# Optimization experiments

Measured on AMD Instinct MI355X. Metric: run time of the kernel, lower is better.

## Reference

```python
"""Hybrid decoder trunk: DEPTH layers, each = pre-RMSNorm -> one combined input projection whose columns are
partitioned among three parallel causal token mixers (MLA, chunked GLA, FoX) plus the branch gates ->
per-branch D_MODEL-wide projections merged by per-channel sigmoid gates -> one output projection -> residual;
then pre-RMSNorm -> SwiGLU FFN -> residual.

Inputs:  x (BATCH, SEQ, D_MODEL) float32, positions (BATCH, SEQ) int32, per-layer weights stacked on a leading DEPTH axis.
Output:  (BATCH, SEQ, D_MODEL).
"""
import jax, jax.numpy as jnp
from jax import lax
import numpy as np

D_MODEL = 2048
BATCH = 1
SEQ = 8192
DEPTH = 4

BRANCH_WIDTH = D_MODEL // 2
N_BRANCH = 3
MLA_NOPE = 128
MLA_ROPE = 64
MLA_V = 128
MLA_HEADS = BRANCH_WIDTH // MLA_V
MLA_Q_RANK = 512
MLA_KV_RANK = 512
ROPE_THETA = 10000.0
GLA_HEADS = 4
GLA_DV = BRANCH_WIDTH // GLA_HEADS
GLA_DK = GLA_DV // 2
GLA_GATE_RANK = 16
GLA_TAU = 16.0
GLA_CHUNK = 64
FOX_DH = 128
FOX_HEADS = BRANCH_WIDTH // FOX_DH
FORGET_BIAS_INIT = 3.0
FFN_HIDDEN = ((8 * D_MODEL + 3 * 256 - 1) // (3 * 256)) * 256
Q_BLOCK = 128
EPS = 1e-6
NEG_INF = -1e30

SPLIT_SIZES = (
    MLA_Q_RANK,
    MLA_KV_RANK,
    MLA_ROPE,
    GLA_HEADS * GLA_DK,
    GLA_HEADS * GLA_DK,
    GLA_HEADS * GLA_DV,
    GLA_GATE_RANK,
    GLA_HEADS * GLA_DV,
    FOX_HEADS * FOX_DH,
    FOX_HEADS * FOX_DH,
    FOX_HEADS * FOX_DH,
    FOX_HEADS,
    N_BRANCH * D_MODEL,
)
D_IN = sum(SPLIT_SIZES)
SPLIT_IDX = tuple(int(v) for v in np.cumsum(SPLIT_SIZES)[:-1])


def rms_norm(x, g):
    xf = x.astype(jnp.float32)
    y = xf * lax.rsqrt(jnp.mean(xf * xf, axis=-1, keepdims=True) + EPS)
    return (y * g.astype(jnp.float32)).astype(x.dtype)


def rope(x, pos):
    half = x.shape[-1] // 2
    inv = ROPE_THETA ** (-jnp.arange(half, dtype=jnp.float32) / half)
    ang = pos.astype(jnp.float32)[:, :, None] * inv
    cos = jnp.cos(ang)[:, :, None, :]
    sin = jnp.sin(ang)[:, :, None, :]
    x1 = x[..., :half].astype(jnp.float32)
    x2 = x[..., half:].astype(jnp.float32)
    return jnp.concatenate([x1 * cos - x2 * sin, x2 * cos + x1 * sin], axis=-1).astype(x.dtype)


def block_causal_attention(q, k, v, scale, log_f_cum=None):
    """Causal softmax attention swept over 128-query blocks.
    q,k: [B,S,H,dk]; v: [B,S,H,dv]; log_f_cum: [B,S,H] inclusive cumsum of log forget gates or None.
    With log_f_cum, logit[t,s] += F[t] - F[s] = sum_{s<j<=t} log f[j]."""
    B, S, H, dk = q.shape
    nb = S // Q_BLOCK
    q_blocks = q.reshape(B, nb, Q_BLOCK, H, dk).swapaxes(0, 1)
    key_pos = jnp.arange(S)
    use_forget = log_f_cum is not None
    if use_forget:
        f_keys = log_f_cum.astype(jnp.float32).swapaxes(1, 2)
        f_blocks = log_f_cum.astype(jnp.float32).reshape(B, nb, Q_BLOCK, H).swapaxes(0, 1)
        xs = (jnp.arange(nb), q_blocks, f_blocks)
    else:
        xs = (jnp.arange(nb), q_blocks)

    def one_block(args):
        i, q_blk = args[0], args[1]
        s = jnp.einsum('bqhd,bkhd->bhqk', q_blk, k, preferred_element_type=jnp.float32) * scale
        if use_forget:
            s = s + args[2].swapaxes(1, 2)[..., None] - f_keys[:, :, None, :]
        q_pos = i * Q_BLOCK + jnp.arange(Q_BLOCK)
        s = jnp.where(key_pos[None, :] <= q_pos[:, None], s, NEG_INF)
        p = jax.nn.softmax(s, axis=-1).astype(v.dtype)
        return jnp.einsum('bhqk,bkhd->bqhd', p, v)

    out = lax.map(one_block, xs)
    return out.swapaxes(0, 1).reshape(B, S, H, v.shape[-1])


def gla_chunked(q, k, v, log_a):
    """Gated linear attention, S_t = diag(a_t) S_{t-1} + k_t^T v_t, o_t = q_t S_t, in chunks of GLA_CHUNK.
    q,k,log_a: [B,S,H,dk]; v: [B,S,H,dv]. Returns [B,S,H,dv] float32."""
    B, S, H, dk = q.shape
    dv = v.shape[-1]
    C = GLA_CHUNK
    n = S // C

    def to_chunks(t):
        return t.astype(jnp.float32).reshape(B, n, C, H, t.shape[-1]).transpose(1, 0, 3, 2, 4)

    qc, kc, vc, ac = to_chunks(q), to_chunks(k), to_chunks(v), to_chunks(log_a)
    causal = jnp.tril(jnp.ones((C, C), dtype=bool))[:, :, None]

    def step(state, inp):
        qi, ki, vi, ai = inp
        b = jnp.cumsum(ai, axis=-2)
        diff = b[:, :, :, None, :] - b[:, :, None, :, :]
        decay = jnp.exp(jnp.where(causal, diff, -jnp.inf))
        attn = jnp.einsum('bhid,bhjd,bhijd->bhij', qi, ki, decay)
        o = (jnp.einsum('bhij,bhjv->bhiv', attn, vi)
             + jnp.einsum('bhid,bhdv->bhiv', qi * jnp.exp(b), state))
        b_last = b[:, :, -1:, :]
        new_state = (jnp.exp(b_last[:, :, 0, :])[..., None] * state
                     + jnp.einsum('bhjd,bhjv->bhdv', ki * jnp.exp(b_last - b), vi))
        return new_state, o

    init = jnp.zeros((B, H, dk, dv), jnp.float32)
    _, o = lax.scan(step, init, (qc, kc, vc, ac))
    return o.transpose(1, 0, 3, 2, 4).reshape(B, S, H, dv)


def hybrid_layer(x, pos, g_mix, w_in, g_cq, w_uq, g_ckv, w_ukv, g_mla_q, g_mla_k,
                 w_a2, b_a, g_gla_o, g_fox_q, g_fox_k, b_f, w_branch, w_out,
                 g_ffn, w_gu, w_down):
    B, S, _ = x.shape
    h = rms_norm(x, g_mix)
    proj = h @ w_in
    (cq, ckv, kr, gq, gk, gv, ga, gr, fq, fk, fv, fl, gates) = jnp.split(proj, SPLIT_IDX, axis=-1)

    q_a = (rms_norm(cq, g_cq) @ w_uq).reshape(B, S, MLA_HEADS, MLA_NOPE + MLA_ROPE)
    kv_a = (rms_norm(ckv, g_ckv) @ w_ukv).reshape(B, S, MLA_HEADS, MLA_NOPE + MLA_V)
    k_nope, v_a = kv_a[..., :MLA_NOPE], kv_a[..., MLA_NOPE:]
    k_a = jnp.concatenate([k_nope, jnp.broadcast_to(kr[:, :, None, :], (B, S, MLA_HEADS, MLA_ROPE))], axis=-1)
    q_a = rms_norm(q_a, g_mla_q)
    k_a = rms_norm(k_a, g_mla_k)
    q_a = jnp.concatenate([q_a[..., :MLA_NOPE], rope(q_a[..., MLA_NOPE:], pos)], axis=-1)
    k_a = jnp.concatenate([k_a[..., :MLA_NOPE], rope(k_a[..., MLA_NOPE:], pos)], axis=-1)
    o_a = block_causal_attention(q_a, k_a, v_a, (MLA_NOPE + MLA_ROPE) ** -0.5)

    q_b = gq.reshape(B, S, GLA_HEADS, GLA_DK) * (GLA_DK ** -0.5)
    k_b = gk.reshape(B, S, GLA_HEADS, GLA_DK)
    v_b = gv.reshape(B, S, GLA_HEADS, GLA_DV)
    log_a = (jax.nn.log_sigmoid((ga @ w_a2 + b_a).astype(jnp.float32)) / GLA_TAU).reshape(B, S, GLA_HEADS, GLA_DK)
    o_b = gla_chunked(q_b, k_b, v_b, log_a).astype(x.dtype)
    o_b = rms_norm(o_b, g_gla_o) * jax.nn.silu(gr.reshape(B, S, GLA_HEADS, GLA_DV))

    q_c = rms_norm(fq.reshape(B, S, FOX_HEADS, FOX_DH), g_fox_q)
    k_c = rms_norm(fk.reshape(B, S, FOX_HEADS, FOX_DH), g_fox_k)
    v_c = fv.reshape(B, S, FOX_HEADS, FOX_DH)
    log_f_cum = jnp.cumsum(jax.nn.log_sigmoid((fl + b_f).astype(jnp.float32)), axis=1)
    o_c = block_causal_attention(q_c, k_c, v_c, FOX_DH ** -0.5, log_f_cum)

    branches = jnp.stack([o_a.reshape(B, S, BRANCH_WIDTH), o_b.reshape(B, S, BRANCH_WIDTH),
                          o_c.reshape(B, S, BRANCH_WIDTH)], axis=2)
    y = jnp.einsum('bsnc,ncd->bsnd', branches, w_branch)
    g = jax.nn.sigmoid(gates.reshape(B, S, N_BRANCH, D_MODEL))
    merged = jnp.einsum('bsnd,bsnd->bsd', y, g)
    x = x + merged @ w_out

    h2 = rms_norm(x, g_ffn)
    gate, up = jnp.split(h2 @ w_gu, 2, axis=-1)
    return x + (jax.nn.silu(gate) * up) @ w_down


def setup_inputs(seed: int = 0) -> dict:
    key = jax.random.key(seed)
    ks = jax.random.split(key, 24)
    f32 = jnp.float32

    def w(k, shape, fan_in):
        return jax.random.normal(k, shape, f32) * (fan_in ** -0.5)

    def gain(k, shape):
        return 1.0 + 0.02 * jax.random.normal(k, shape, f32)

    L = DEPTH
    x = jax.random.normal(ks[0], (BATCH, SEQ, D_MODEL), f32)
    offset = jax.random.randint(ks[1], (BATCH, 1), 0, SEQ, dtype=jnp.int32)
    positions = (jnp.arange(SEQ, dtype=jnp.int32)[None, :] + offset).astype(jnp.int32)
    return {
        "x": x,
        "positions": positions,
        "g_mix": gain(ks[2], (L, D_MODEL)),
        "w_in": w(ks[3], (L, D_MODEL, D_IN), D_MODEL),
        "g_cq": gain(ks[4], (L, MLA_Q_RANK)),
        "w_uq": w(ks[5], (L, MLA_Q_RANK, MLA_HEADS * (MLA_NOPE + MLA_ROPE)), MLA_Q_RANK),
        "g_ckv": gain(ks[6], (L, MLA_KV_RANK)),
        "w_ukv": w(ks[7], (L, MLA_KV_RANK, MLA_HEADS * (MLA_NOPE + MLA_V)), MLA_KV_RANK),
        "g_mla_q": gain(ks[8], (L, MLA_NOPE + MLA_ROPE)),
        "g_mla_k": gain(ks[9], (L, MLA_NOPE + MLA_ROPE)),
        "w_a2": w(ks[10], (L, GLA_GATE_RANK, GLA_HEADS * GLA_DK), GLA_GATE_RANK),
        "b_a": 0.1 * jax.random.normal(ks[11], (L, GLA_HEADS * GLA_DK), f32),
        "g_gla_o": gain(ks[12], (L, GLA_DV)),
        "g_fox_q": gain(ks[13], (L, FOX_DH)),
        "g_fox_k": gain(ks[14], (L, FOX_DH)),
        "b_f": FORGET_BIAS_INIT + 0.1 * jax.random.normal(ks[15], (L, FOX_HEADS), f32),
        "w_branch": w(ks[16], (L, N_BRANCH, BRANCH_WIDTH, D_MODEL), BRANCH_WIDTH),
        "w_out": w(ks[17], (L, D_MODEL, D_MODEL), D_MODEL),
        "g_ffn": gain(ks[18], (L, D_MODEL)),
        "w_gu": w(ks[19], (L, D_MODEL, 2 * FFN_HIDDEN), D_MODEL),
        "w_down": w(ks[20], (L, FFN_HIDDEN, D_MODEL), FFN_HIDDEN),
    }


def reference(x, positions, g_mix, w_in, g_cq, w_uq, g_ckv, w_ukv, g_mla_q, g_mla_k,
              w_a2, b_a, g_gla_o, g_fox_q, g_fox_k, b_f, w_branch, w_out,
              g_ffn, w_gu, w_down):
    h = x
    for l in range(DEPTH):
        h = hybrid_layer(h, positions, g_mix[l], w_in[l], g_cq[l], w_uq[l], g_ckv[l], w_ukv[l],
                         g_mla_q[l], g_mla_k[l], w_a2[l], b_a[l], g_gla_o[l], g_fox_q[l],
                         g_fox_k[l], b_f[l], w_branch[l], w_out[l], g_ffn[l], w_gu[l], w_down[l])
    return h
```

## Files before the change

kernel.hip:

```cpp
#include <hip/hip_runtime.h>
#include <cstdio>
#include <cstdint>

constexpr int S = 8192, DM = 2048, DEPTH = 4;
constexpr int D_IN = 13400, FFH = 5632;
constexpr int C_CQ = 0, C_CKV = 512, C_KR = 1024, C_GQ = 1088, C_GK = 1600, C_GV = 2112, C_GA = 3136, C_GR = 3152,
              C_FQ = 4176, C_FK = 5200, C_FV = 6224, C_FL = 7248, C_GATES = 7256;
constexpr float EPS = 1e-6f;
#define MK_WSTRIDE 149946368ull
constexpr int NP_G = 13568;


namespace pg8 {
#define PG8_LAS __attribute__((address_space(3)))
typedef unsigned short bf16_t;
typedef short bf16x8 __attribute__((ext_vector_type(8)));
typedef float f32x4 __attribute__((ext_vector_type(4)));
typedef unsigned u32x4 __attribute__((ext_vector_type(4)));
constexpr int BM = 256, BK = 64, HALF = 128, HTB = HALF * BK * 2  , STAGE_BYTES = 8 * HTB, NXCD = 8, WGM = 8;

__host__ __device__ __forceinline__ int lds_byte(int r, int c) { const int st = (r >> 4) * 2 + (c >> 5), rr = r & 15, cc = c & 31, ob = rr * 64 + cc * 2; return st * 1024 + (ob ^ (((ob >> 9) & 1) << 5)); }
__host__ __device__ __forceinline__ void stage_rc(int b, int& R, int& C) { const int st = b / 1024, sb = b % 1024, swz = sb ^ (((sb >> 9) & 1) << 5); R = (st >> 1) * 16 + swz / 64; C = (st & 1) * 32 + (swz % 64) / 2; }
__host__ __device__ __forceinline__ int perm32(int rho) { const int n = rho >> 4, i = rho & 15; return 8 * (i >> 2) + 4 * n + (i & 3); }

// ... 500 lines not shown
    __device__ __forceinline__ void operator()(const f32x4 (&acc)[2][2][4][2], const Unit& u, int wr, int wc, int fr, int fq) const {
        const int row0 = u.pm * 256 + wr * 64 + fr, col0 = u.pn * 128 + wc * 32 + 8 * fq;
#pragma unroll
        for (int ai = 0; ai < 2; ++ai)
#pragma unroll
            for (int m = 0; m < 4; ++m) { const int row = row0 + ai * 128 + m * 16; bf16_t* rowp = O + (size_t)row * ldc + col0;
                const float rs = RT[wr * 64 + fr + ai * 128 + m * 16];
                float r[8];
#pragma unroll
                for (int n = 0; n < 2; ++n)
#pragma unroll
                    for (int e = 0; e < 4; ++e) { const float g = acc[ai][0][m][n][e] * rs, up = acc[ai][1][m][n][e] * rs; r[n * 4 + e] = g * fast_sigmoid(g) * up; }
                u32x4 w; w.x = cvt_pk_bf16(r[0], r[1]); w.y = cvt_pk_bf16(r[2], r[3]); w.z = cvt_pk_bf16(r[4], r[5]); w.w = cvt_pk_bf16(r[6], r[7]);
                *(u32x4*)rowp = w; }
    }
};
struct EpiResidF32 {
    static constexpr bool PERM = false, AFTER_DRAIN = false;
    const float* R; float* C; int ldc;
    __device__ __forceinline__ void operator()(const f32x4 (&acc)[2][2][4][2], const Unit& u, int wr, int wc, int fr, int fq) const {
        const int row0 = u.pm * 256 + wr * 64 + fr, col0 = u.pn * 256 + wc * 32 + 4 * fq;
#pragma unroll
        for (int ai = 0; ai < 2; ++ai)
#pragma unroll
            for (int m = 0; m < 4; ++m) { const size_t ro = (size_t)(row0 + ai * 128 + m * 16) * ldc + col0;
#pragma unroll
                for (int bj = 0; bj < 2; ++bj)
#pragma unroll
                    for (int n = 0; n < 2; ++n) { const f32x4 r = *(const f32x4*)(R + ro + bj * 128 + n * 16); *(f32x4*)(C + ro + bj * 128 + n * 16) = r + acc[ai][bj][m][n]; } }
    }
};
struct EpiResidNorm {
    static constexpr bool PERM = true, AFTER_DRAIN = true;
    const void* R; void* C; int ldc; bf16_t* XB; float* SSP; const float* g; int emit; int rb, cb;
    __device__ __forceinline__ void operator()(const f32x4 (&)[2][2][4][2], const Unit&, int, int, int, int) const {}
    template <bool RB, bool CB>
    __device__ __forceinline__ void body(const f32x4 (&acc)[2][2][4][2], const Unit& u, int wr, int wc, int fr, int fq, LAS float* P, const f32x4 (&g0)[2], const f32x4 (&g1)[2]) const {
        const int col0 = u.pn * 256 + wc * 32 + 8 * fq;
#pragma unroll
        for (int ai = 0; ai < 2; ++ai) {
            f32x4 rv[4][2][2]; u32x4 rw[4][2];
#pragma unroll
            for (int m = 0; m < 4; ++m)
#pragma unroll
                for (int bj = 0; bj < 2; ++bj) { const size_t ro = (size_t)(u.pm * 256 + ai * 128 + wr * 64 + m * 16 + fr) * ldc + col0;
                    if (RB) rw[m][bj] = *(const u32x4*)((const bf16_t*)R + ro + bj * 128);
                    else { rv[m][bj][0] = *(const f32x4*)((const float*)R + ro + bj * 128); rv[m][bj][1] = *(const f32x4*)((const float*)R + ro + bj * 128 + 4); } }
#pragma unroll
            for (int m = 0; m < 4; ++m) { const int rl = ai * 128 + wr * 64 + m * 16 + fr; const size_t ro = (size_t)(u.pm * 256 + rl) * ldc + col0; float s = 0.f;
#pragma unroll
                for (int bj = 0; bj < 2; ++bj) {
                    f32x4 r0, r1;
                    if (RB) { const u32x4 w = rw[m][bj];
                        r0 = (f32x4){__uint_as_float(w.x << 16), __uint_as_float(w.x & 0xffff0000u), __uint_as_float(w.y << 16), __uint_as_float(w.y & 0xffff0000u)};
                        r1 = (f32x4){__uint_as_float(w.z << 16), __uint_as_float(w.z & 0xffff0000u), __uint_as_float(w.w << 16), __uint_as_float(w.w & 0xffff0000u)}; }
                    else { r0 = rv[m][bj][0]; r1 = rv[m][bj][1]; }
                    const f32x4 x0 = r0 + acc[ai][bj][m][0], x1 = r1 + acc[ai][bj][m][1];
                    if (CB) { u32x4 w; w.x = cvt_pk_bf16(x0[0], x0[1]); w.y = cvt_pk_bf16(x0[2], x0[3]); w.z = cvt_pk_bf16(x1[0], x1[1]); w.w = cvt_pk_bf16(x1[2], x1[3]);
                        *(u32x4*)((bf16_t*)C + ro + bj * 128) = w; }
                    else { *(f32x4*)((float*)C + ro + bj * 128) = x0; *(f32x4*)((float*)C + ro + bj * 128 + 4) = x1; }
                    if (emit) { s += ((x0[0] * x0[0] + x0[1] * x0[1]) + (x0[2] * x0[2] + x0[3] * x0[3])) + ((x1[0] * x1[0] + x1[1] * x1[1]) + (x1[2] * x1[2] + x1[3] * x1[3]));
                        const f32x4 y0 = x0 * g0[bj], y1 = x1 * g1[bj];
                        u32x4 w; w.x = cvt_pk_bf16(y0[0], y0[1]); w.y = cvt_pk_bf16(y0[2], y0[3]); w.z = cvt_pk_bf16(y1[0], y1[1]); w.w = cvt_pk_bf16(y1[2], y1[3]);
                        *(u32x4*)(XB + ro + bj * 128) = w; } }
                if (emit) { s += __shfl_xor(s, 16); s += __shfl_xor(s, 32); if (fq == 0) P[rl * 4 + wc] = s; } }
            asm volatile("" ::: "memory"); }
    }
    __device__ __forceinline__ void fused(const f32x4 (&acc)[2][2][4][2], const Unit& u, int wr, int wc, int fr, int fq, LAS unsigned char* lds, int wid, int lane) const {
        LAS float* P = (LAS float*)lds;
        const int col0 = u.pn * 256 + wc * 32 + 8 * fq;
        f32x4 g0[2], g1[2];
#pragma unroll
        for (int bj = 0; bj < 2; ++bj) { g0[bj] = emit ? *(const f32x4*)(g + col0 + bj * 128) : (f32x4){0.f, 0.f, 0.f, 0.f}; g1[bj] = emit ? *(const f32x4*)(g + col0 + bj * 128 + 4) : (f32x4){0.f, 0.f, 0.f, 0.f}; }
        if (rb && cb) body<true, true>(acc, u, wr, wc, fr, fq, P, g0, g1);
        else if (rb) body<true, false>(acc, u, wr, wc, fr, fq, P, g0, g1);
        else body<false, true>(acc, u, wr, wc, fr, fq, P, g0, g1);
        if (emit) {
            asm volatile("s_waitcnt lgkmcnt(0)" ::: "memory"); __builtin_amdgcn_s_barrier(); asm volatile("" ::: "memory");
            const int t = wid * 64 + lane;
            if (t < 256) { const f32x4 p = *(const LAS f32x4*)(P + t * 4); SSP[(size_t)(u.pm * 256 + t) * 8 + u.pn] = (p.x + p.y) + (p.z + p.w); }
            asm volatile("s_waitcnt lgkmcnt(0)" ::: "memory"); __builtin_amdgcn_s_barrier(); asm volatile("" ::: "memory");
        }
    }
};

struct BranchOrder {
    pg8::StaticOrder T;
    __device__ void init(int G, int c) { T.init(S, DM, G, c); }
    __device__ bool next(int i, Unit& u) const { Unit t; const int n = i % 3; if (!T.next(i / 3, t)) return false; u.pm = 32 * n + t.pm; u.pn = 8 * n + t.pn; return true; }
    __device__ __forceinline__ void a_ready(const Unit&) const {}
    __device__ __forceinline__ void done(const Unit&) const {}
};
struct EpiGateMergeAll {
    static constexpr bool PERM = true, AFTER_DRAIN = false;
    const bf16_t* G; int ldg; bf16_t* PART; bf16_t* Mb; int ldc;
    __device__ __forceinline__ void operator()(const f32x4 (&acc)[2][2][4][2], const Unit& u, int wr, int wc, int fr, int fq) const {
        const int n = u.pn >> 3, pm = u.pm & 31, pn = u.pn & 7;
        const int row0 = pm * 256 + wr * 64 + fr, col0 = pn * 256 + wc * 32 + 8 * fq;
        bf16_t* dst = (n < 2) ? PART : Mb;
#pragma unroll
        for (int ai = 0; ai < 2; ++ai) {
            u32x4 gw[4][2], pw[4][2];
#pragma unroll
            for (int m = 0; m < 4; ++m)
#pragma unroll
                for (int bj = 0; bj < 2; ++bj) { const size_t row = (size_t)(row0 + ai * 128 + m * 16);
                    gw[m][bj] = *(const u32x4*)(G + row * ldg + n * DM + col0 + bj * 128);
                    pw[m][bj] = (n > 0) ? *(const u32x4*)(PART + row * ldc + col0 + bj * 128) : (u32x4){0u, 0u, 0u, 0u}; }
#pragma unroll
// ... 13 lines not shown
struct Args {
    const float* in[21]; float* out; unsigned char* ws;
    int pro_lo, pro_hi;
    int l_lo, l_hi, ph_lo, ph_hi;
    int li, pad;
};
struct Frame {
    LAS unsigned char* lds; volatile LAS unsigned* MISC; gu32* ctl;
    int tid, lane, wave, G, vcu;
};
__device__ __forceinline__ Frame relaunder(const Frame& F0) {
    Frame F = F0; int t = F0.tid, v = F0.vcu, g = F0.G;
    asm volatile("" : "+v"(t)); asm volatile("" : "+s"(v)); asm volatile("" : "+s"(g));
    F.tid = t; F.lane = t & 63; F.wave = __builtin_amdgcn_readfirstlane(t >> 6); F.vcu = v; F.G = g; return F;
}
#ifndef MK_WSTRIDE
#define MK_WSTRIDE 0
#endif
constexpr size_t WSTRIDE = MK_WSTRIDE;
constexpr size_t WBYTES = WSTRIDE ? (size_t)DEPTH * WSTRIDE : LW_BYTES;
constexpr size_t A_PROJ = WS_W + WBYTES, A_HN = A_PROJ + 212 * MiB, A_OA = A_HN + 32 * MiB, A_OB = A_OA + 16 * MiB, A_OC = A_OB + 16 * MiB, A_MERGED = A_OC + 16 * MiB,
                 A_CQN = A_MERGED + 64 * MiB, A_MQ = A_CQN + 16 * MiB, A_MK = A_MQ + 24 * MiB, A_MV = A_MK + 24 * MiB, A_FQ = A_MV + 16 * MiB, A_FK = A_FQ + 16 * MiB, A_FCUM = A_FK + 16 * MiB,
                 A_QT = A_FCUM + 1 * MiB, A_KT = A_QT + 8 * MiB, A_BLAST = A_KT + 8 * MiB, A_KVP = A_BLAST + 1 * MiB, A_SPREV = A_KVP + 64 * MiB, A_CS = A_SPREV + 32 * MiB, A_KRR = A_CS + 2 * MiB,
                 A_KRSS = A_KRR + 2 * MiB, A_HN2 = A_KRSS + 1 * MiB, A_SSPA = A_HN2 + 32 * MiB, A_SSPB = A_SSPA + 1 * MiB, A_XR = A_SSPB + 1 * MiB, A_END = A_XR + 32 * MiB;
typedef const __attribute__((address_space(4))) Args* ArgsP;
__device__ __forceinline__ int lnd_s(int v) { asm volatile("" : "+s"(v)); return v; }
__device__ __forceinline__ int lnd_v(int v) { asm volatile("" : "+v"(v)); return v; }
#define WSP(T, off) ((T*)(a->ws + (off)))
__device__ __forceinline__ ArgsP get_args() { ArgsP p = (ArgsP)__builtin_amdgcn_kernarg_segment_ptr(); asm volatile("" : "+s"(p)); return p; }

constexpr int I_IN = (DM / 64) * ((D_IN + 63) / 64), I_UQ = (512 / 64) * (1536 / 64), I_UKV = (512 / 64) * (2048 / 64), I_BR = (1024 / 64) * (DM / 64), I_OUT = (DM / 64) * (DM / 64),
              I_GU = (DM / 64) * (2 * FFH / 64), I_DN = (FFH / 64) * (DM / 64);
constexpr int NITEMS = I_IN + I_UQ + I_UKV + 3 * I_BR + I_OUT + I_GU + I_DN;
struct CvItem { const float* src; bf16_t* dst; int K, N, k0, n0, kind; };
__device__ __forceinline__ CvItem cv_decode(ArgsP a, int l, int r) {
    unsigned char* wb = a->ws + WS_W + (size_t)l * WSTRIDE;
    CvItem it;
    if (r < I_IN) { it.src = a->in[3] + (size_t)l * DM * D_IN; it.dst = (bf16_t*)(wb + LW_WIN); it.K = DM; it.N = D_IN; it.kind = 1; }
    else if ((r -= I_IN) < I_UQ) { it.src = a->in[5] + (size_t)l * 512 * 1536; it.dst = (bf16_t*)(wb + LW_WUQ); it.K = 512; it.N = 1536; it.kind = 2; }
    else if ((r -= I_UQ) < I_UKV) { it.src = a->in[7] + (size_t)l * 512 * 2048; it.dst = (bf16_t*)(wb + LW_WUKV); it.K = 512; it.N = 2048; it.kind = 0; }
    else if ((r -= I_UKV) < 3 * I_BR) { const int n = r / I_BR; r -= n * I_BR; it.src = a->in[16] + (size_t)(l * 3 + n) * 1024 * DM; it.dst = (bf16_t*)(wb + LW_WBR) + (size_t)n * DM * 1024; it.K = 1024; it.N = DM; it.kind = 0; }
    else if ((r -= 3 * I_BR) < I_OUT) { it.src = a->in[17] + (size_t)l * DM * DM; it.dst = (bf16_t*)(wb + LW_WOUT); it.K = DM; it.N = DM; it.kind = 0; }
    else if ((r -= I_OUT) < I_GU) { it.src = a->in[19] + (size_t)l * DM * 2 * FFH; it.dst = (bf16_t*)(wb + LW_WGU); it.K = DM; it.N = 2 * FFH; it.kind = 3; }
    else { r -= I_GU; it.src = a->in[20] + (size_t)l * FFH * DM; it.dst = (bf16_t*)(wb + LW_WDN); it.K = FFH; it.N = DM; it.kind = 0; }
    const int nblk = (it.N + 63) >> 6, kb = r / nblk, nb = r - kb * nblk; it.k0 = 64 * kb; it.n0 = 64 * nb;
    return it;
}
__device__ __forceinline__ void cv_load(const CvItem& it, int lane, f32x4 (&v)[8][2]) {
    const int n4 = lane & 15, kq = lane >> 4, n = it.n0 + 4 * n4;
    const bool ok = n < it.N;
    const float* src = it.src + (size_t)(it.k0 + 2 * kq) * it.N + n;
#pragma unroll
    for (int ii = 0; ii < 8; ++ii)
#pragma unroll
        for (int t = 0; t < 2; ++t) v[ii][t] = ok ? __builtin_nontemporal_load((const f32x4*)(src + (size_t)(8 * ii + t) * it.N)) : (f32x4){0.f, 0.f, 0.f, 0.f};
}
__device__ __forceinline__ void cv_store(const CvItem& it, const f32x4 (&v)[8][2], LAS unsigned* scr, int lane) {
    const int n4 = lane & 15, kq = lane >> 4;
#pragma unroll
    for (int ii = 0; ii < 8; ++ii)
#pragma unroll
        for (int e = 0; e < 4; ++e) scr[(4 * n4 + e) * 34 + kq + 4 * ii] = cvt_pk_bf16(v[ii][0][e], v[ii][1][e]);
    asm volatile("s_waitcnt lgkmcnt(0)" ::: "memory");
    const int c8 = lane & 7;
#pragma unroll
    for (int j = 0; j < 8; ++j) { const int nn = (lane >> 3) + 8 * j, n = it.n0 + nn;
        typedef unsigned u32x2 __attribute__((ext_vector_type(2)));
        const u32x2 lo = *(const LAS u32x2*)(scr + nn * 34 + 4 * c8), hi2 = *(const LAS u32x2*)(scr + nn * 34 + 4 * c8 + 2);
        const int dr = it.kind == 0 ? n : (it.kind == 1 ? map_in(n) : (it.kind == 2 ? map_uq(n) : map_gu(n)));
        if (n < it.N) *(u32x4*)(it.dst + (size_t)dr * it.K + it.k0 + 8 * c8) = (u32x4){lo.x, lo.y, hi2.x, hi2.y}; }
    asm volatile("s_waitcnt lgkmcnt(0)" ::: "memory");
}
__device__ __forceinline__ void cv_run(ArgsP a, int l0, int first, int stride, int count, LAS unsigned* scr, int lane, int P = NITEMS, int OFF = 0) {
    if (count <= 0) return;
    CvItem cur = cv_decode(a, l0 + first / P, OFF + first % P);
    f32x4 v[8][2]; cv_load(cur, lane, v);
    for (int i = 1; i <= count; ++i) {
        CvItem nxt = cur; f32x4 w[8][2];
        if (i < count) { const int r = first + i * stride; nxt = cv_decode(a, l0 + r / P, OFF + r % P); cv_load(nxt, lane, w); }
        cv_store(cur, v, scr, lane);
        if (i < count) { cur = nxt;
#pragma unroll
            for (int ii = 0; ii < 8; ++ii) { v[ii][0] = w[ii][0]; v[ii][1] = w[ii][1]; } }
    }
}
constexpr int CV_W1 = 96, CV_R1 = 7, CV_B1 = 0, CV_W4 = 128, CV_R4 = 6, CV_B4 = CV_B1 + CV_W1 * CV_R1 * 8, CV_W8 = 128, CV_R8 = 7, CV_B8 = CV_B4 + CV_W4 * CV_R4 * 8;
constexpr int CV_END = (CV_B8 + CV_W8 * CV_R8 * 8) < NITEMS ? (CV_B8 + CV_W8 * CV_R8 * 8) : NITEMS, CV_TAIL = NITEMS - CV_END;
__device__ __forceinline__ void prologue_weights(const Frame& F0, int l_lo, int l_hi) {
    const Frame F = relaunder(F0);
    ArgsP a = get_args();
    LAS unsigned* scr = (LAS unsigned*)(F.lds + RING_OFF + F.wave * 16384);
    const int gw = F.vcu * NWAVES + F.wave, NGW = F.G * NWAVES, total = (l_hi - l_lo) * NITEMS;
    cv_run(a, l_lo, gw, NGW, gw < total ? (total - gw + NGW - 1) / NGW : 0, scr, F.lane);
    if (l_hi - l_lo == 1 && l_lo == 0 && CV_TAIL > 0) {
        const int tot2 = (DEPTH - 1) * CV_TAIL, g2 = (gw + NGW / 2) % NGW;
        cv_run(a, 1, g2, NGW, g2 < tot2 ? (tot2 - g2 + NGW - 1) / NGW : 0, scr, F.lane, CV_TAIL, CV_END);
    }
}
__device__ __forceinline__ void convert_slice(const Frame& F0, int l, int base, int rank, int W, int R) {
    if (l >= DEPTH) return;
    const Frame F = relaunder(F0);
    ArgsP a = get_args();
    LAS unsigned* scr = (LAS unsigned*)(F.lds + RING_OFF + F.wave * 16384);
    const int first = base + rank * 8 + F.wave, stride = W * 8;
    int count = 0; if (first < NITEMS) { count = (NITEMS - first + stride - 1) / stride; if (count > R) count = R; }
    cv_run(a, l, first, stride, count, scr, F.lane);
}
__device__ __forceinline__ void phase_rms0(const Frame& F0, const float* X, const float* g, bf16_t* O, float* SSP) {
    const Frame F = relaunder(F0);
    const int gw = F.vcu * NWAVES + F.wave, NGW = F.G * NWAVES, lane = F.lane;
    for (int m = gw; m < S; m += NGW) {
        const f32x4* xr = (const f32x4*)(X + (size_t)m * DM) + lane; const f32x4* gr = (const f32x4*)g + lane;
        f32x4 v[8]; float s = 0.f;
#pragma unroll
        for (int j = 0; j < 8; ++j) { v[j] = xr[64 * j]; s += (v[j].x * v[j].x + v[j].y * v[j].y) + (v[j].z * v[j].z + v[j].w * v[j].w); }
        s = wave_sum(s);
        unsigned long long* o8 = (unsigned long long*)(O + (size_t)m * DM) + lane;
#pragma unroll
        for (int j = 0; j < 8; ++j) { const f32x4 gg = gr[64 * j];
            o8[64 * j] = (unsigned long long)pk2(v[j].x * gg.x, v[j].y * gg.y) | ((unsigned long long)pk2(v[j].z * gg.z, v[j].w * gg.w) << 32); }
        if (lane < 2) *(f32x4*)(SSP + (size_t)m * 8 + 4 * lane) = (f32x4){lane == 0 ? s : 0.f, 0.f, 0.f, 0.f};
    }
}
constexpr int RT_OFF = 131072;
__device__ __forceinline__ int first_unit_pm(int nN, int G, int cidx) {
    const int nM = S / 256, nwg = nM * nN; if (cidx >= nwg) return -1;
    int wgid = cidx; { const int q = nwg / pg8::NXCD, r = nwg % pg8::NXCD, xcd = wgid % pg8::NXCD, off = wgid / pg8::NXCD; wgid = (xcd < r ? xcd * (q + 1) : r * (q + 1) + (xcd - r) * q) + off; }
    const int nig = pg8::WGM * nN, gid = wgid / nig, fm = gid * pg8::WGM, gsz = (nM - fm) < pg8::WGM ? (nM - fm) : pg8::WGM;
    return fm + ((wgid % nig) % gsz);
}
__device__ __forceinline__ void fill_rstd_table(const Frame& F0, const float* SSP, int pm) {
    const Frame F = relaunder(F0);
    if (F.tid < 256) { const int row = pm * 256 + F.tid;
        const f32x4 s0 = *(const f32x4*)(SSP + (size_t)row * 8), s1 = *(const f32x4*)(SSP + (size_t)row * 8 + 4);
        ((LAS float*)(F.lds + RT_OFF))[F.tid] = rsqrtf((((s0.x + s0.y) + (s0.z + s0.w)) + ((s1.x + s1.y) + (s1.z + s1.w))) * (1.f / DM) + EPS); }
    __syncthreads();
}

__device__ __forceinline__ float log_sigmoid_f(float x) { return fminf(x, 0.f) - __logf(1.f + __expf(-fabsf(x))); }
__device__ __forceinline__ void unpack8(const u32x4 w, float (&f)[8]) {
    f[0] = bflo(w.x); f[1] = bfhi(w.x); f[2] = bflo(w.y); f[3] = bfhi(w.y); f[4] = bflo(w.z); f[5] = bfhi(w.z); f[6] = bflo(w.w); f[7] = bfhi(w.w);
}
__device__ __forceinline__ u32x4 pack8f(const float (&f)[8]) { u32x4 w; w.x = cvt_pk_bf16(f[0], f[1]); w.y = cvt_pk_bf16(f[2], f[3]); w.z = cvt_pk_bf16(f[4], f[5]); w.w = cvt_pk_bf16(f[6], f[7]); return w; }

__device__ __forceinline__ void sincos_d(double a, double& sn, double& cn) {
    const double TWO_PI = 6.283185307179586476925286766559, HALF_PI = 1.5707963267948966192313216916398;
    const double k = rint(a / TWO_PI); double r = a - k * TWO_PI;
    const double q = rint(r / HALF_PI); r = r - q * HALF_PI; const int qi = ((int)q) & 3;
    const double r2 = r * r;
    const double sp = r * (1.0 + r2 * (-1.0 / 6 + r2 * (1.0 / 120 + r2 * (-1.0 / 5040 + r2 * (1.0 / 362880 + r2 * (-1.0 / 39916800 + r2 * (1.0 / 6227020800.0)))))));
    const double cp = 1.0 + r2 * (-0.5 + r2 * (1.0 / 24 + r2 * (-1.0 / 720 + r2 * (1.0 / 40320 + r2 * (-1.0 / 3628800 + r2 * (1.0 / 479001600.0 + r2 * (-1.0 / 87178291200.0)))))));
    if (qi == 0) { sn = sp; cn = cp; } else if (qi == 1) { sn = cp; cn = -sp; } else if (qi == 2) { sn = -sp; cn = -cp; } else { sn = -cp; cn = sp; }
}
// ... 365 lines not shown
            att::prime<true>(H, x, (char*)lds_generic, Sm);
            for (int pass = 0; pass < 2; ++pass) att::block<true>(H, pass ? 31 - x : x, 31 - x, (char*)lds_generic, Sm);
        } else {
            const att::HeadRef H{WSP(bf16_t, A_FQ) + (size_t)h * S * 128, WSP(bf16_t, A_FK) + (size_t)h * S * 128, WSP(bf16_t, A_PROJ) + P_FV + h * 128, WSP(bf16_t, A_OC) + h * 128, WSP(float, A_FCUM) + (size_t)h * S};
            att::Seam<false> Sm;
            att::prime<false>(H, x, (char*)lds_generic, Sm);
            for (int pass = 0; pass < 2; ++pass) att::block<false>(H, pass ? 31 - x : x, 31 - x, (char*)lds_generic, Sm);
        }
    }
}
__device__ __forceinline__ void phase_gla_out(const Frame& F0, unsigned char* lds_generic, int l) {
    const Frame F = relaunder(F0);
    for (int it = lnd_s((int)blockIdx.x); it < 256; it += F.G) {
        ArgsP a = get_args();
        const int h = it & 7, idx = it >> 3;
        if ((idx >> 4) == 1) gla_out_unit(F, (char*)lds_generic, h * 16 + (idx & 15), l, a);
    }
}

__global__ void __launch_bounds__(NTHREADS, 2) mk_fwd(Args args_unused) {
    extern __shared__ __attribute__((aligned(16))) unsigned char lds[];
    Frame F;
    F.lds = (LAS unsigned char*)lds; F.MISC = (volatile LAS unsigned*)(F.lds + MISC_OFF);
    F.tid = threadIdx.x; F.lane = F.tid & 63; F.wave = __builtin_amdgcn_readfirstlane(F.tid >> 6);
    F.G = gridDim.x; { const int bx = blockIdx.x; F.vcu = (F.G % 8 == 0) ? (bx % 8) * (F.G / 8) + bx / 8 : bx; }
    for (int u = F.tid; u < (LDS_BYTES - LDSCTL_OFF) / 4; u += NTHREADS) ((LAS unsigned*)(F.lds + LDSCTL_OFF))[u] = 0u;
    __syncthreads();
    XcdBarrier bar;
    { ArgsP a = get_args(); F.ctl = (gu32*)(a->ws + WS_CTL); bar = xcd_barrier_post((unsigned*)(F.ctl + CW_BAR) + a->li * XCD_BAR_WORDS, F.MISC + 8); }
    int l_lo, l_hi, lo, hi, lazy;
    { ArgsP a = get_args(); const int p0 = a->pro_lo, p1 = a->pro_hi; l_lo = a->l_lo; l_hi = a->l_hi; lo = a->ph_lo; hi = a->ph_hi; lazy = a->pad;
      if (p0 == 0 && p1 > 0) rope_tables(F);
      prologue_weights(F, p0, p1);
      if (p0 == 0 && p1 > 0 && l_lo == 0 && l_hi > 0 && lo == 0) phase_rms0(F, a->in[0], a->in[2], WSP(bf16_t, A_HN), WSP(float, A_SSPA));
      if (p1 > p0 && l_hi > l_lo) xcd_barrier(bar); }

#define IN(k) (lo <= (k) && (k) < hi)
#define SEAM(k) do { if (!(l == l_hi - 1 && (k) == hi - 1)) xcd_barrier(bar); } while (0)
#define WB(off) ((const bf16_t*)(a->ws + WS_W + (size_t)l * WSTRIDE + (off)))
    for (int l = l_lo; l < l_hi; ++l) {
        if (IN(1)) { { ArgsP a = get_args();
            pg8::Gemm g{WSP(bf16_t, A_HN), WB(LW_WIN), S, NP, DM, DM, DM}; pg8::StaticOrder So; So.init(S, NP, lnd_s(F.G), lnd_s((int)blockIdx.x));
            { const int pm0 = first_unit_pm(NP / 256, lnd_s(F.G), lnd_s((int)blockIdx.x)); if (pm0 >= 0) fill_rstd_table(F, WSP(float, A_SSPA), pm0); }
            EpiStoreBf16 E{WSP(bf16_t, A_PROJ), NP, (const LAS float*)(F.lds + RT_OFF)};
            pg8::gemm_phase<EpiStoreBf16, pg8::StaticOrder, true, true>(F.lds + RING_OFF, g, So, E); }
            if (lazy && (int)blockIdx.x >= 256 - CV_W1) convert_slice(F, l + 1, CV_B1, (int)blockIdx.x - (256 - CV_W1), CV_W1, CV_R1);
            SEAM(1);
        }
        if (IN(2)) { phase_prep(F, l); SEAM(2); }
        if (IN(3)) { {
            gla_scan(F);
            pg8::StaticOrder So; So.init(S, 2048, lnd_s(F.G), lnd_s((int)blockIdx.x));
            { ArgsP a = get_args(); pg8::Gemm g{WSP(bf16_t, A_CQN), WB(LW_WUQ), S, 2048, 512, 1024, 512};
              EpiMlaQ E{WSP(bf16_t, A_MQ), a->in[8] + l * 192, WSP(float, A_CS)};
              pg8::gemm_phase<EpiMlaQ, pg8::StaticOrder, false, true>(F.lds + RING_OFF, g, So, E); }
            { ArgsP a = get_args(); pg8::Gemm g{WSP(bf16_t, A_CQN) + 512, WB(LW_WUKV), S, 2048, 512, 1024, 512};
              EpiMlaKV E{WSP(bf16_t, A_MK), WSP(bf16_t, A_MV), a->in[9] + l * 192, WSP(float, A_KRR), WSP(float, A_KRSS)};
              pg8::gemm_phase<EpiMlaKV, pg8::StaticOrder, false, true>(F.lds + RING_OFF, g, So, E); } }
            SEAM(3);
        }
        if (IN(4)) { { phase_attn(F, lds + RING_OFF, l); phase_gla_out(F, lds + RING_OFF, l); }
            if (lazy && (int)blockIdx.x >= 256 - CV_W4) convert_slice(F, l + 1, CV_B4, (int)blockIdx.x - (256 - CV_W4), CV_W4, CV_R4);
            SEAM(4); }
        if (IN(5)) { { ArgsP a = get_args();
            BranchOrder So; So.init(lnd_s(F.G), lnd_s((int)blockIdx.x));
            pg8::Gemm g{WSP(bf16_t, A_OA), WB(LW_WBR), 3 * S, 3 * DM, 1024, 1024, 1024};
            EpiGateMergeAll E{WSP(bf16_t, A_PROJ) + P_GATES, NP, WSP(bf16_t, A_MERGED), WSP(bf16_t, A_HN), DM};
            pg8::gemm_phase<EpiGateMergeAll, BranchOrder, true, true>(F.lds + RING_OFF, g, So, E); }
            SEAM(5);
        }
        if (IN(6)) { { ArgsP a = get_args();
            pg8::Gemm g{WSP(bf16_t, A_HN), WB(LW_WOUT), S, DM, DM, DM, DM}; pg8::StaticOrder So; So.init(S, DM, lnd_s(F.G), lnd_s((int)blockIdx.x));
            EpiResidNorm E{(l == 0) ? (const void*)a->in[0] : (const void*)WSP(bf16_t, A_XR), (void*)WSP(bf16_t, A_XR), DM, WSP(bf16_t, A_HN2), WSP(float, A_SSPB), a->in[18] + l * DM, 1, (l == 0) ? 0 : 1, 1};
            pg8::gemm_phase<EpiResidNorm, pg8::StaticOrder, false, true>(F.lds + RING_OFF, g, So, E); }
            SEAM(6);
        }
        if (IN(8)) { { ArgsP a = get_args();
            pg8::Gemm g{WSP(bf16_t, A_HN2), WB(LW_WGU), S, 2 * FFH, DM, DM, DM}; pg8::StaticOrder So; So.init(S, 2 * FFH, lnd_s(F.G), lnd_s((int)blockIdx.x));
            { const int pm0 = first_unit_pm(2 * FFH / 256, lnd_s(F.G), lnd_s((int)blockIdx.x)); if (pm0 >= 0) fill_rstd_table(F, WSP(float, A_SSPB), pm0); }
            EpiSwiglu E{WSP(bf16_t, A_PROJ), FFH, (const LAS float*)(F.lds + RT_OFF)};
            pg8::gemm_phase<EpiSwiglu, pg8::StaticOrder, true, true>(F.lds + RING_OFF, g, So, E); }
            if (lazy && (int)blockIdx.x >= 256 - CV_W8) convert_slice(F, l + 1, CV_B8, (int)blockIdx.x - (256 - CV_W8), CV_W8, CV_R8);
            SEAM(8);
        }
        if (IN(9)) { { ArgsP a = get_args();
            pg8::Gemm g{WSP(bf16_t, A_PROJ), WB(LW_WDN), S, DM, FFH, FFH, FFH}; pg8::StaticOrder So; So.init(S, DM, lnd_s(F.G), lnd_s((int)blockIdx.x));
            EpiResidNorm E{(const void*)WSP(bf16_t, A_XR), (l + 1 < DEPTH) ? (void*)WSP(bf16_t, A_XR) : (void*)a->out, DM, WSP(bf16_t, A_HN), WSP(float, A_SSPA), a->in[2] + (l + 1 < DEPTH ? l + 1 : l) * DM, (l + 1 < DEPTH) ? 1 : 0, 1, (l + 1 < DEPTH) ? 1 : 0};
            pg8::gemm_phase<EpiResidNorm, pg8::StaticOrder, false, true>(F.lds + RING_OFF, g, So, E); }
            SEAM(9);
        }
    }
#undef IN
#undef SEAM
}

}

extern "C" void kernel_launch(void* const* d_in, const int* in_sizes, int n_in, void* d_out, int out_size, void* d_ws, size_t ws_size, hipStream_t stream) {
    static int grid = 0;
    if (grid == 0) {
        int dev = 0, cus = 0;
        if (n_in != 21 || out_size != S * DM || ws_size < mk::A_END) { fprintf(stderr, "kernel_launch: unexpected shapes / workspace (%d inputs, out %d, ws %zu < %zu)\n", n_in, out_size, ws_size, (size_t)mk::A_END); grid = -1; return; }
        if (hipGetDevice(&dev) != hipSuccess || hipDeviceGetAttribute(&cus, hipDeviceAttributeMultiprocessorCount, dev) != hipSuccess) { grid = -1; return; }
        if (hipFuncSetAttribute((const void*)mk::mk_fwd, hipFuncAttributeMaxDynamicSharedMemorySize, mk::LDS_BYTES) != hipSuccess) { fprintf(stderr, "hipFuncSetAttribute failed\n"); grid = -1; return; }
        int per_cu = 0;
        if (hipOccupancyMaxActiveBlocksPerMultiprocessor(&per_cu, (const void*)mk::mk_fwd, mk::NTHREADS, mk::LDS_BYTES) != hipSuccess || per_cu < 1) { fprintf(stderr, "occupancy query: %d blocks per CU\n", per_cu); (void)hipGetLastError(); }
        grid = cus;
        if (cus != 256) { fprintf(stderr, "kernel_launch: this kernel's unit deal (one 256x256 unit per workgroup in the N = 2048 GEMM phases, one row panel per workgroup in the wide ones) needs exactly 256 CUs, found %d\n", cus); grid = -1; return; }
    }
    if (grid < 0) return;
    (void)hipMemsetAsync((unsigned char*)d_ws + mk::WS_CTL, 0, mk::CTL_ZERO_BYTES, stream);
    mk::Args a{};
    for (int i = 0; i < 21; ++i) a.in[i] = (const float*)d_in[i];
    a.out = (float*)d_out; a.ws = (unsigned char*)d_ws;
    const int lazy = (grid == 256) ? 1 : 0;
    a.pro_lo = 0; a.pro_hi = lazy ? 1 : DEPTH; a.l_lo = 0; a.l_hi = DEPTH; a.ph_lo = 0; a.ph_hi = 10; a.li = 0; a.pad = lazy;
    mk::mk_fwd<<<dim3(grid), mk::NTHREADS, mk::LDS_BYTES, stream>>>(a);
}
```

Before: 6.977 ms.

## Fold RMSNorm gains into bf16 weight conversion and feed residual stream directly to GEMMs

Multiplies the RMSNorm gain vectors into the rows of the input-projection and gate/up weights during the fp32-to-bf16 weight conversion. The residual epilogues then no longer write a separate gained, normalized bf16 copy of the hidden state. The input and FFN GEMMs read the bf16 residual buffer directly, with the per-row rstd still applied in their epilogues. This saves two full activation writes and reads per layer, at the cost of extra gain loads in the conversion pass and slightly different rounding, since the gain is applied before bf16 rounding of the weights.

```diff
diff --git a/kernel.hip b/kernel.hip
--- a/kernel.hip
+++ b/kernel.hip
@@ -556,10 +556,10 @@
 };
 struct EpiResidNorm {
     static constexpr bool PERM = true, AFTER_DRAIN = true;
-    const void* R; void* C; int ldc; bf16_t* XB; float* SSP; const float* g; int emit; int rb, cb;
+    const void* R; void* C; int ldc; float* SSP; int emit; int rb, cb;
     __device__ __forceinline__ void operator()(const f32x4 (&)[2][2][4][2], const Unit&, int, int, int, int) const {}
     template <bool RB, bool CB>
-    __device__ __forceinline__ void body(const f32x4 (&acc)[2][2][4][2], const Unit& u, int wr, int wc, int fr, int fq, LAS float* P, const f32x4 (&g0)[2], const f32x4 (&g1)[2]) const {
+    __device__ __forceinline__ void body(const f32x4 (&acc)[2][2][4][2], const Unit& u, int wr, int wc, int fr, int fq, LAS float* P) const {
         const int col0 = u.pn * 256 + wc * 32 + 8 * fq;
 #pragma unroll
         for (int ai = 0; ai < 2; ++ai) {
@@ -583,22 +583,15 @@
                     if (CB) { u32x4 w; w.x = cvt_pk_bf16(x0[0], x0[1]); w.y = cvt_pk_bf16(x0[2], x0[3]); w.z = cvt_pk_bf16(x1[0], x1[1]); w.w = cvt_pk_bf16(x1[2], x1[3]);
                         *(u32x4*)((bf16_t*)C + ro + bj * 128) = w; }
                     else { *(f32x4*)((float*)C + ro + bj * 128) = x0; *(f32x4*)((float*)C + ro + bj * 128 + 4) = x1; }
-                    if (emit) { s += ((x0[0] * x0[0] + x0[1] * x0[1]) + (x0[2] * x0[2] + x0[3] * x0[3])) + ((x1[0] * x1[0] + x1[1] * x1[1]) + (x1[2] * x1[2] + x1[3] * x1[3]));
-                        const f32x4 y0 = x0 * g0[bj], y1 = x1 * g1[bj];
-                        u32x4 w; w.x = cvt_pk_bf16(y0[0], y0[1]); w.y = cvt_pk_bf16(y0[2], y0[3]); w.z = cvt_pk_bf16(y1[0], y1[1]); w.w = cvt_pk_bf16(y1[2], y1[3]);
-                        *(u32x4*)(XB + ro + bj * 128) = w; } }
+                    if (emit) s += ((x0[0] * x0[0] + x0[1] * x0[1]) + (x0[2] * x0[2] + x0[3] * x0[3])) + ((x1[0] * x1[0] + x1[1] * x1[1]) + (x1[2] * x1[2] + x1[3] * x1[3])); }
                 if (emit) { s += __shfl_xor(s, 16); s += __shfl_xor(s, 32); if (fq == 0) P[rl * 4 + wc] = s; } }
             asm volatile("" ::: "memory"); }
     }
     __device__ __forceinline__ void fused(const f32x4 (&acc)[2][2][4][2], const Unit& u, int wr, int wc, int fr, int fq, LAS unsigned char* lds, int wid, int lane) const {
         LAS float* P = (LAS float*)lds;
-        const int col0 = u.pn * 256 + wc * 32 + 8 * fq;
-        f32x4 g0[2], g1[2];
-#pragma unroll
-        for (int bj = 0; bj < 2; ++bj) { g0[bj] = emit ? *(const f32x4*)(g + col0 + bj * 128) : (f32x4){0.f, 0.f, 0.f, 0.f}; g1[bj] = emit ? *(const f32x4*)(g + col0 + bj * 128 + 4) : (f32x4){0.f, 0.f, 0.f, 0.f}; }
-        if (rb && cb) body<true, true>(acc, u, wr, wc, fr, fq, P, g0, g1);
-        else if (rb) body<true, false>(acc, u, wr, wc, fr, fq, P, g0, g1);
-        else body<false, true>(acc, u, wr, wc, fr, fq, P, g0, g1);
+        if (rb && cb) body<true, true>(acc, u, wr, wc, fr, fq, P);
+        else if (rb) body<true, false>(acc, u, wr, wc, fr, fq, P);
+        else body<false, true>(acc, u, wr, wc, fr, fq, P);
         if (emit) {
             asm volatile("s_waitcnt lgkmcnt(0)" ::: "memory"); __builtin_amdgcn_s_barrier(); asm volatile("" ::: "memory");
             const int t = wid * 64 + lane;
@@ -678,21 +671,22 @@
 constexpr int I_IN = (DM / 64) * ((D_IN + 63) / 64), I_UQ = (512 / 64) * (1536 / 64), I_UKV = (512 / 64) * (2048 / 64), I_BR = (1024 / 64) * (DM / 64), I_OUT = (DM / 64) * (DM / 64),
               I_GU = (DM / 64) * (2 * FFH / 64), I_DN = (FFH / 64) * (DM / 64);
 constexpr int NITEMS = I_IN + I_UQ + I_UKV + 3 * I_BR + I_OUT + I_GU + I_DN;
-struct CvItem { const float* src; bf16_t* dst; int K, N, k0, n0, kind; };
+struct CvItem { const float* src; bf16_t* dst; const float* gk; int K, N, k0, n0, kind; };
 __device__ __forceinline__ CvItem cv_decode(ArgsP a, int l, int r) {
     unsigned char* wb = a->ws + WS_W + (size_t)l * WSTRIDE;
-    CvItem it;
-    if (r < I_IN) { it.src = a->in[3] + (size_t)l * DM * D_IN; it.dst = (bf16_t*)(wb + LW_WIN); it.K = DM; it.N = D_IN; it.kind = 1; }
+    CvItem it; it.gk = nullptr;
+    if (r < I_IN) { it.src = a->in[3] + (size_t)l * DM * D_IN; it.dst = (bf16_t*)(wb + LW_WIN); it.K = DM; it.N = D_IN; it.kind = 1; it.gk = a->in[2] + l * DM; }
     else if ((r -= I_IN) < I_UQ) { it.src = a->in[5] + (size_t)l * 512 * 1536; it.dst = (bf16_t*)(wb + LW_WUQ); it.K = 512; it.N = 1536; it.kind = 2; }
     else if ((r -= I_UQ) < I_UKV) { it.src = a->in[7] + (size_t)l * 512 * 2048; it.dst = (bf16_t*)(wb + LW_WUKV); it.K = 512; it.N = 2048; it.kind = 0; }
     else if ((r -= I_UKV) < 3 * I_BR) { const int n = r / I_BR; r -= n * I_BR; it.src = a->in[16] + (size_t)(l * 3 + n) * 1024 * DM; it.dst = (bf16_t*)(wb + LW_WBR) + (size_t)n * DM * 1024; it.K = 1024; it.N = DM; it.kind = 0; }
     else if ((r -= 3 * I_BR) < I_OUT) { it.src = a->in[17] + (size_t)l * DM * DM; it.dst = (bf16_t*)(wb + LW_WOUT); it.K = DM; it.N = DM; it.kind = 0; }
-    else if ((r -= I_OUT) < I_GU) { it.src = a->in[19] + (size_t)l * DM * 2 * FFH; it.dst = (bf16_t*)(wb + LW_WGU); it.K = DM; it.N = 2 * FFH; it.kind = 3; }
+    else if ((r -= I_OUT) < I_GU) { it.src = a->in[19] + (size_t)l * DM * 2 * FFH; it.dst = (bf16_t*)(wb + LW_WGU); it.K = DM; it.N = 2 * FFH; it.kind = 3; it.gk = a->in[18] + l * DM; }
     else { r -= I_GU; it.src = a->in[20] + (size_t)l * FFH * DM; it.dst = (bf16_t*)(wb + LW_WDN); it.K = FFH; it.N = DM; it.kind = 0; }
     const int nblk = (it.N + 63) >> 6, kb = r / nblk, nb = r - kb * nblk; it.k0 = 64 * kb; it.n0 = 64 * nb;
     return it;
 }
-__device__ __forceinline__ void cv_load(const CvItem& it, int lane, f32x4 (&v)[8][2]) {
+typedef float f32x2g __attribute__((ext_vector_type(2)));
+__device__ __forceinline__ void cv_load(const CvItem& it, int lane, f32x4 (&v)[8][2], f32x2g (&gv)[8]) {
     const int n4 = lane & 15, kq = lane >> 4, n = it.n0 + 4 * n4;
     const bool ok = n < it.N;
     const float* src = it.src + (size_t)(it.k0 + 2 * kq) * it.N + n;
@@ -700,13 +694,19 @@
     for (int ii = 0; ii < 8; ++ii)
 #pragma unroll
         for (int t = 0; t < 2; ++t) v[ii][t] = ok ? __builtin_nontemporal_load((const f32x4*)(src + (size_t)(8 * ii + t) * it.N)) : (f32x4){0.f, 0.f, 0.f, 0.f};
-}
-__device__ __forceinline__ void cv_store(const CvItem& it, const f32x4 (&v)[8][2], LAS unsigned* scr, int lane) {
+    if (it.gk) {
+#pragma unroll
+        for (int ii = 0; ii < 8; ++ii) gv[ii] = *(const f32x2g*)(it.gk + it.k0 + 2 * kq + 8 * ii); }
+    else {
+#pragma unroll
+        for (int ii = 0; ii < 8; ++ii) gv[ii] = (f32x2g){1.f, 1.f}; }
+}
+__device__ __forceinline__ void cv_store(const CvItem& it, const f32x4 (&v)[8][2], const f32x2g (&gv)[8], LAS unsigned* scr, int lane) {
     const int n4 = lane & 15, kq = lane >> 4;
 #pragma unroll
     for (int ii = 0; ii < 8; ++ii)
 #pragma unroll
-        for (int e = 0; e < 4; ++e) scr[(4 * n4 + e) * 34 + kq + 4 * ii] = cvt_pk_bf16(v[ii][0][e], v[ii][1][e]);
+        for (int e = 0; e < 4; ++e) scr[(4 * n4 + e) * 34 + kq + 4 * ii] = cvt_pk_bf16(v[ii][0][e] * gv[ii].x, v[ii][1][e] * gv[ii].y);
     asm volatile("s_waitcnt lgkmcnt(0)" ::: "memory");
     const int c8 = lane & 7;
 #pragma unroll
@@ -720,14 +720,14 @@
 __device__ __forceinline__ void cv_run(ArgsP a, int l0, int first, int stride, int count, LAS unsigned* scr, int lane, int P = NITEMS, int OFF = 0) {
     if (count <= 0) return;
     CvItem cur = cv_decode(a, l0 + first / P, OFF + first % P);
-    f32x4 v[8][2]; cv_load(cur, lane, v);
+    f32x4 v[8][2]; f32x2g gv[8]; cv_load(cur, lane, v, gv);
     for (int i = 1; i <= count; ++i) {
-        CvItem nxt = cur; f32x4 w[8][2];
-        if (i < count) { const int r = first + i * stride; nxt = cv_decode(a, l0 + r / P, OFF + r % P); cv_load(nxt, lane, w); }
-        cv_store(cur, v, scr, lane);
+        CvItem nxt = cur; f32x4 w[8][2]; f32x2g gw[8];
+        if (i < count) { const int r = first + i * stride; nxt = cv_decode(a, l0 + r / P, OFF + r % P); cv_load(nxt, lane, w, gw); }
+        cv_store(cur, v, gv, scr, lane);
         if (i < count) { cur = nxt;
 #pragma unroll
-            for (int ii = 0; ii < 8; ++ii) { v[ii][0] = w[ii][0]; v[ii][1] = w[ii][1]; } }
+            for (int ii = 0; ii < 8; ++ii) { v[ii][0] = w[ii][0]; v[ii][1] = w[ii][1]; gv[ii] = gw[ii]; } }
     }
 }
 constexpr int CV_W1 = 96, CV_R1 = 7, CV_B1 = 0, CV_W4 = 128, CV_R4 = 6, CV_B4 = CV_B1 + CV_W1 * CV_R1 * 8, CV_W8 = 128, CV_R8 = 7, CV_B8 = CV_B4 + CV_W4 * CV_R4 * 8;
@@ -752,19 +752,18 @@
     int count = 0; if (first < NITEMS) { count = (NITEMS - first + stride - 1) / stride; if (count > R) count = R; }
     cv_run(a, l, first, stride, count, scr, F.lane);
 }
-__device__ __forceinline__ void phase_rms0(const Frame& F0, const float* X, const float* g, bf16_t* O, float* SSP) {
+__device__ __forceinline__ void phase_rms0(const Frame& F0, const float* X, bf16_t* O, float* SSP) {
     const Frame F = relaunder(F0);
     const int gw = F.vcu * NWAVES + F.wave, NGW = F.G * NWAVES, lane = F.lane;
     for (int m = gw; m < S; m += NGW) {
-        const f32x4* xr = (const f32x4*)(X + (size_t)m * DM) + lane; const f32x4* gr = (const f32x4*)g + lane;
+        const f32x4* xr = (const f32x4*)(X + (size_t)m * DM) + lane;
         f32x4 v[8]; float s = 0.f;
 #pragma unroll
         for (int j = 0; j < 8; ++j) { v[j] = xr[64 * j]; s += (v[j].x * v[j].x + v[j].y * v[j].y) + (v[j].z * v[j].z + v[j].w * v[j].w); }
         s = wave_sum(s);
         unsigned long long* o8 = (unsigned long long*)(O + (size_t)m * DM) + lane;
 #pragma unroll
-        for (int j = 0; j < 8; ++j) { const f32x4 gg = gr[64 * j];
-            o8[64 * j] = (unsigned long long)pk2(v[j].x * gg.x, v[j].y * gg.y) | ((unsigned long long)pk2(v[j].z * gg.z, v[j].w * gg.w) << 32); }
+        for (int j = 0; j < 8; ++j) o8[64 * j] = (unsigned long long)pk2(v[j].x, v[j].y) | ((unsigned long long)pk2(v[j].z, v[j].w) << 32);
         if (lane < 2) *(f32x4*)(SSP + (size_t)m * 8 + 4 * lane) = (f32x4){lane == 0 ? s : 0.f, 0.f, 0.f, 0.f};
     }
 }
@@ -1196,7 +1195,7 @@
     { ArgsP a = get_args(); const int p0 = a->pro_lo, p1 = a->pro_hi; l_lo = a->l_lo; l_hi = a->l_hi; lo = a->ph_lo; hi = a->ph_hi; lazy = a->pad;
       if (p0 == 0 && p1 > 0) rope_tables(F);
       prologue_weights(F, p0, p1);
-      if (p0 == 0 && p1 > 0 && l_lo == 0 && l_hi > 0 && lo == 0) phase_rms0(F, a->in[0], a->in[2], WSP(bf16_t, A_HN), WSP(float, A_SSPA));
+      if (p0 == 0 && p1 > 0 && l_lo == 0 && l_hi > 0 && lo == 0) phase_rms0(F, a->in[0], WSP(bf16_t, A_XR), WSP(float, A_SSPA));
       if (p1 > p0 && l_hi > l_lo) xcd_barrier(bar); }
 
 #define IN(k) (lo <= (k) && (k) < hi)
@@ -1204,7 +1203,7 @@
 #define WB(off) ((const bf16_t*)(a->ws + WS_W + (size_t)l * WSTRIDE + (off)))
     for (int l = l_lo; l < l_hi; ++l) {
         if (IN(1)) { { ArgsP a = get_args();
-            pg8::Gemm g{WSP(bf16_t, A_HN), WB(LW_WIN), S, NP, DM, DM, DM}; pg8::StaticOrder So; So.init(S, NP, lnd_s(F.G), lnd_s((int)blockIdx.x));
+            pg8::Gemm g{WSP(bf16_t, A_XR), WB(LW_WIN), S, NP, DM, DM, DM}; pg8::StaticOrder So; So.init(S, NP, lnd_s(F.G), lnd_s((int)blockIdx.x));
             { const int pm0 = first_unit_pm(NP / 256, lnd_s(F.G), lnd_s((int)blockIdx.x)); if (pm0 >= 0) fill_rstd_table(F, WSP(float, A_SSPA), pm0); }
             EpiStoreBf16 E{WSP(bf16_t, A_PROJ), NP, (const LAS float*)(F.lds + RT_OFF)};
             pg8::gemm_phase<EpiStoreBf16, pg8::StaticOrder, true, true>(F.lds + RING_OFF, g, So, E); }
@@ -1235,12 +1234,12 @@
         }
         if (IN(6)) { { ArgsP a = get_args();
             pg8::Gemm g{WSP(bf16_t, A_HN), WB(LW_WOUT), S, DM, DM, DM, DM}; pg8::StaticOrder So; So.init(S, DM, lnd_s(F.G), lnd_s((int)blockIdx.x));
-            EpiResidNorm E{(l == 0) ? (const void*)a->in[0] : (const void*)WSP(bf16_t, A_XR), (void*)WSP(bf16_t, A_XR), DM, WSP(bf16_t, A_HN2), WSP(float, A_SSPB), a->in[18] + l * DM, 1, (l == 0) ? 0 : 1, 1};
+            EpiResidNorm E{(l == 0) ? (const void*)a->in[0] : (const void*)WSP(bf16_t, A_XR), (void*)WSP(bf16_t, A_XR), DM, WSP(float, A_SSPB), 1, (l == 0) ? 0 : 1, 1};
             pg8::gemm_phase<EpiResidNorm, pg8::StaticOrder, false, true>(F.lds + RING_OFF, g, So, E); }
             SEAM(6);
         }
         if (IN(8)) { { ArgsP a = get_args();
-            pg8::Gemm g{WSP(bf16_t, A_HN2), WB(LW_WGU), S, 2 * FFH, DM, DM, DM}; pg8::StaticOrder So; So.init(S, 2 * FFH, lnd_s(F.G), lnd_s((int)blockIdx.x));
+            pg8::Gemm g{WSP(bf16_t, A_XR), WB(LW_WGU), S, 2 * FFH, DM, DM, DM}; pg8::StaticOrder So; So.init(S, 2 * FFH, lnd_s(F.G), lnd_s((int)blockIdx.x));
             { const int pm0 = first_unit_pm(2 * FFH / 256, lnd_s(F.G), lnd_s((int)blockIdx.x)); if (pm0 >= 0) fill_rstd_table(F, WSP(float, A_SSPB), pm0); }
             EpiSwiglu E{WSP(bf16_t, A_PROJ), FFH, (const LAS float*)(F.lds + RT_OFF)};
             pg8::gemm_phase<EpiSwiglu, pg8::StaticOrder, true, true>(F.lds + RING_OFF, g, So, E); }
@@ -1249,7 +1248,7 @@
         }
         if (IN(9)) { { ArgsP a = get_args();
             pg8::Gemm g{WSP(bf16_t, A_PROJ), WB(LW_WDN), S, DM, FFH, FFH, FFH}; pg8::StaticOrder So; So.init(S, DM, lnd_s(F.G), lnd_s((int)blockIdx.x));
-            EpiResidNorm E{(const void*)WSP(bf16_t, A_XR), (l + 1 < DEPTH) ? (void*)WSP(bf16_t, A_XR) : (void*)a->out, DM, WSP(bf16_t, A_HN), WSP(float, A_SSPA), a->in[2] + (l + 1 < DEPTH ? l + 1 : l) * DM, (l + 1 < DEPTH) ? 1 : 0, 1, (l + 1 < DEPTH) ? 1 : 0};
+            EpiResidNorm E{(const void*)WSP(bf16_t, A_XR), (l + 1 < DEPTH) ? (void*)WSP(bf16_t, A_XR) : (void*)a->out, DM, WSP(float, A_SSPA), (l + 1 < DEPTH) ? 1 : 0, 1, (l + 1 < DEPTH) ? 1 : 0};
             pg8::gemm_phase<EpiResidNorm, pg8::StaticOrder, false, true>(F.lds + RING_OFF, g, So, E); }
             SEAM(9);
         }
```

After: 6.924 ms. No clear change (-0.8%).
